# Performance work log

Hardware: AMD Instinct MI355X
Metric: run time of the kernel (lower is better)

## Reference

```python
import jax, jax.numpy as jnp
from jax import lax

D_MODEL = 4096
BATCH = 4
SEQ = 2048
DEPTH = 2

PLE_DIM = 256
N_BRANCHES = 3
BRANCH_WIDTH = D_MODEL // 2
GMLP_CHUNK = 128
GMLP_GROUPS = 8
SWA_HEAD_DIM = 64
SWA_Q_HEADS = BRANCH_WIDTH // SWA_HEAD_DIM
SWA_KV_HEADS = 4
SWA_WINDOW = 128
SWA_BLOCK = 128
ROT_DIM = SWA_HEAD_DIM // 4
ROPE_THETA = 500000.0
MLSTM_HEADS = 4
MLSTM_V_DIM = BRANCH_WIDTH // MLSTM_HEADS
MLSTM_QK_DIM = MLSTM_V_DIM // 2
MLSTM_CHUNK = 64
GATE_SOFTCAP = 15.0
NORM_EPS = 1e-6
NEG_INF = -1e30

SPLIT_SIZES = (
    BRANCH_WIDTH, BRANCH_WIDTH, BRANCH_WIDTH,
    SWA_Q_HEADS * SWA_HEAD_DIM, SWA_KV_HEADS * SWA_HEAD_DIM,
    SWA_KV_HEADS * SWA_HEAD_DIM, BRANCH_WIDTH,
    MLSTM_HEADS * MLSTM_QK_DIM, MLSTM_HEADS * MLSTM_QK_DIM,
    MLSTM_HEADS * MLSTM_V_DIM, MLSTM_HEADS, MLSTM_HEADS,
    BRANCH_WIDTH, BRANCH_WIDTH,
    N_BRANCHES * D_MODEL,
)
N_IN = sum(SPLIT_SIZES)


def rms_norm(x, g):
    xf = x.astype(jnp.float32)
    y = xf * lax.rsqrt(jnp.mean(xf * xf, axis=-1, keepdims=True) + NORM_EPS)
    return (y * g.astype(jnp.float32)).astype(x.dtype)


def layer_norm(x, g, b):
    xf = x.astype(jnp.float32)
    mu = jnp.mean(xf, axis=-1, keepdims=True)
    var = jnp.mean(jnp.square(xf - mu), axis=-1, keepdims=True)
    y = (xf - mu) * lax.rsqrt(var + NORM_EPS)
    return (y * g.astype(jnp.float32) + b.astype(jnp.float32)).astype(x.dtype)


def softcap(z):
    return GATE_SOFTCAP * jnp.tanh(z / GATE_SOFTCAP)


def apply_partial_rope(t, cos, sin):
    half = ROT_DIM // 2
    t1 = t[..., :half].astype(jnp.float32)
    t2 = t[..., half:ROT_DIM].astype(jnp.float32)
    rot = jnp.concatenate([t1 * cos - t2 * sin, t2 * cos + t1 * sin], axis=-1).astype(t.dtype)
    return jnp.concatenate([rot, t[..., ROT_DIM:]], axis=-1)


def gmlp_branch(u, v, ln_g, ln_b, ws, bs):
    B, S, W = v.shape
    nc = S // GMLP_CHUNK
    u = jax.nn.gelu(u, approximate=False)
    v = layer_norm(jax.nn.gelu(v, approximate=False), ln_g, ln_b)
    vg = v.reshape(B, nc, GMLP_CHUNK, GMLP_GROUPS, W // GMLP_GROUPS)
    w_causal = jnp.tril(ws)
    mixed = jnp.einsum('gts,bnsgc->bntgc', w_causal, vg) + bs.T[None, None, :, :, None]
    return u * mixed.reshape(B, S, W)


def swa_branch(q, k, v, sinks, cos, sin):
    B, S, _ = q.shape
    G = SWA_Q_HEADS // SWA_KV_HEADS
    nb = S // SWA_BLOCK
    q = apply_partial_rope(q.reshape(B, S, SWA_Q_HEADS, SWA_HEAD_DIM), cos, sin)
    k = apply_partial_rope(k.reshape(B, S, SWA_KV_HEADS, SWA_HEAD_DIM), cos, sin)
    v = v.reshape(B, S, SWA_KV_HEADS, SWA_HEAD_DIM)
    qb = q.reshape(B, nb, SWA_BLOCK, SWA_KV_HEADS, G, SWA_HEAD_DIM)

    def band(t):
        tp = jnp.pad(t, ((0, 0), (SWA_BLOCK, 0), (0, 0), (0, 0)))
        tp = tp.reshape(B, nb + 1, SWA_BLOCK, SWA_KV_HEADS, SWA_HEAD_DIM)
        return jnp.concatenate([tp[:, :-1], tp[:, 1:]], axis=2)

    kb, vb = band(k), band(v)
    s = jnp.einsum('bnqhgd,bnkhd->bnhgqk', qb, kb).astype(jnp.float32) * (SWA_HEAD_DIM ** -0.5)
    qi = jnp.arange(SWA_BLOCK)[:, None]
    kj = jnp.arange(2 * SWA_BLOCK)[None, :]
    diff = qi + SWA_BLOCK - kj
    local = (diff >= 0) & (diff < SWA_WINDOW)
    not_pad = (jnp.arange(nb)[:, None, None] > 0) | (kj >= SWA_BLOCK)[None]
    mask = local[None] & not_pad
    s = jnp.where(mask[None, :, None, None], s, NEG_INF)
    sink = sinks.astype(jnp.float32).reshape(SWA_KV_HEADS, G)[None, None, :, :, None, None]
    sink = jnp.broadcast_to(sink, s.shape[:-1] + (1,))
    probs = jax.nn.softmax(jnp.concatenate([s, sink], axis=-1), axis=-1)[..., :-1]
    o = jnp.einsum('bnhgqk,bnkhd->bnqhgd', probs.astype(v.dtype), vb)
    return o.reshape(B, S, SWA_Q_HEADS * SWA_HEAD_DIM)


def mlstm_chunkwise(q, k, v, ig, lf):
    B, S, H, dk = q.shape
    dv = v.shape[-1]
    L = MLSTM_CHUNK
    nc = S // L

    def to_chunks(t):
        if t.ndim == 4:
            return t.reshape(B, nc, L, H, t.shape[-1]).transpose(1, 0, 3, 2, 4)
        return t.reshape(B, nc, L, H).transpose(1, 0, 3, 2)

    causal = jnp.tril(jnp.ones((L, L), dtype=bool))

    def step(carry, xs):
        C, n, m = carry
        qc, kc, vc, ic, fc = xs
        b = jnp.cumsum(fc, axis=-1)
        log_d = b[..., :, None] - b[..., None, :] + ic[..., None, :]
        log_d = jnp.where(causal, log_d, NEG_INF)
        m_inter = b + m[..., None]
        m_t = jnp.maximum(m_inter, jnp.max(log_d, axis=-1))
        s = jnp.einsum('bhqd,bhkd->bhqk', qc, kc) * jnp.exp(log_d - m_t[..., None])
        a = jnp.exp(m_inter - m_t)
        num = jnp.einsum('bhqk,bhkv->bhqv', s, vc) + a[..., None] * jnp.einsum('bhqd,bhdv->bhqv', qc, C)
        den = jnp.sum(s, axis=-1) + a * jnp.einsum('bhqd,bhd->bhq', qc, n)
        h = num / jnp.maximum(jnp.abs(den), jnp.exp(-m_t))[..., None]
        g = b[..., -1]
        w_log = g[..., None] - b + ic
        m_new = jnp.maximum(g + m, jnp.max(w_log, axis=-1))
        w = jnp.exp(w_log - m_new[..., None])
        decay = jnp.exp(g + m - m_new)
        C = decay[..., None, None] * C + jnp.einsum('bhl,bhld,bhlv->bhdv', w, kc, vc)
        n = decay[..., None] * n + jnp.einsum('bhl,bhld->bhd', w, kc)
        return (C, n, m_new), h

    init = (jnp.zeros((B, H, dk, dv), jnp.float32), jnp.zeros((B, H, dk), jnp.float32),
            jnp.zeros((B, H), jnp.float32))
    _, hs = lax.scan(step, init, (to_chunks(q), to_chunks(k), to_chunks(v), to_chunks(ig), to_chunks(lf)))
    return hs.transpose(1, 0, 3, 2, 4).reshape(B, S, H, dv)


def mlstm_branch(q, k, v, i_pre, f_pre, o_pre, ib, fb, norm_g):
    B, S, _ = q.shape
    qf = q.reshape(B, S, MLSTM_HEADS, MLSTM_QK_DIM).astype(jnp.float32) * (MLSTM_QK_DIM ** -0.5)
    kf = k.reshape(B, S, MLSTM_HEADS, MLSTM_QK_DIM).astype(jnp.float32)
    vf = v.reshape(B, S, MLSTM_HEADS, MLSTM_V_DIM).astype(jnp.float32)
    ig = softcap(i_pre.astype(jnp.float32) + ib.astype(jnp.float32))
    lf = jax.nn.log_sigmoid(softcap(f_pre.astype(jnp.float32) + fb.astype(jnp.float32)))
    h = mlstm_chunkwise(qf, kf, vf, ig, lf)
    h = h * lax.rsqrt(jnp.mean(h * h, axis=-1, keepdims=True) + NORM_EPS)
    h = h.reshape(B, S, MLSTM_HEADS * MLSTM_V_DIM) * norm_g.astype(jnp.float32)
    return h.astype(o_pre.dtype) * jax.nn.sigmoid(o_pre)


def split_columns(proj):
    idx, acc = [], 0
    for sz in SPLIT_SIZES[:-1]:
        acc += sz
        idx.append(acc)
    return jnp.split(proj, idx, axis=-1)


def hybrid_layer(x, p_l, cos, sin, norm_pre, w_in, gmlp_ln_g, gmlp_ln_b, gmlp_ws, gmlp_bs,
                 attn_sinks, mlstm_ib, mlstm_fb, mlstm_norm_g, w_branch, w_out, norm_post,
                 ple_proj, ple_norm, ple_gate):
    B, S, D = x.shape
    h = rms_norm(x, norm_pre)
    proj = jnp.einsum('bsd,dn->bsn', h, w_in)
    (a_u, a_v, a_z, b_q, b_k, b_v, b_z,
     c_q, c_k, c_v, c_i, c_f, c_o, c_z, gates) = split_columns(proj)
    y_a = gmlp_branch(a_u, a_v, gmlp_ln_g, gmlp_ln_b, gmlp_ws, gmlp_bs) * jax.nn.silu(a_z)
    y_b = swa_branch(b_q, b_k, b_v, attn_sinks, cos, sin) * jax.nn.silu(b_z)
    y_c = mlstm_branch(c_q, c_k, c_v, c_i, c_f, c_o, mlstm_ib, mlstm_fb, mlstm_norm_g) * jax.nn.silu(c_z)
    ys = jnp.stack([y_a, y_b, y_c], axis=2)
    br = jnp.einsum('bsjc,jcd->bsjd', ys, w_branch)
    g = jax.nn.sigmoid(gates.reshape(B, S, N_BRANCHES, D))
    mixed = jnp.sum(g * br, axis=2)
    x = x + rms_norm(jnp.einsum('bsd,de->bse', mixed, w_out), norm_post)
    e = rms_norm(jnp.einsum('bsp,pd->bsd', p_l, ple_proj), ple_norm)
    x = x + jax.nn.sigmoid(jnp.einsum('bsd,de->bse', x, ple_gate)) * e
    return x


def setup_inputs(seed: int = 0) -> dict:
    key = jax.random.key(seed)
    ks = jax.random.split(key, 20)

    def nrm(k, shape, scale):
        return jax.random.normal(k, shape, jnp.float32) * scale

    x = nrm(ks[0], (BATCH, SEQ, D_MODEL), 1.0)
    p = nrm(ks[1], (DEPTH, BATCH, SEQ, PLE_DIM), 1.0)
    start = jax.random.randint(ks[2], (BATCH, 1), 0, 4096, dtype=jnp.int32)
    positions = start + jnp.arange(SEQ, dtype=jnp.int32)[None, :]
    norm_pre = 1.0 + nrm(ks[3], (DEPTH, D_MODEL), 0.05)
    w_in = nrm(ks[4], (DEPTH, D_MODEL, N_IN), D_MODEL ** -0.5)
    gmlp_ln_g = 1.0 + nrm(ks[5], (DEPTH, BRANCH_WIDTH), 0.05)
    gmlp_ln_b = nrm(ks[6], (DEPTH, BRANCH_WIDTH), 0.02)
    gmlp_ws = nrm(ks[7], (DEPTH, GMLP_GROUPS, GMLP_CHUNK, GMLP_CHUNK), GMLP_CHUNK ** -0.5)
    gmlp_bs = 1.0 + nrm(ks[8], (DEPTH, GMLP_GROUPS, GMLP_CHUNK), 0.05)
    attn_sinks = nrm(ks[9], (DEPTH, SWA_Q_HEADS), 0.5)
    mlstm_ib = nrm(ks[10], (DEPTH, MLSTM_HEADS), 0.1)
    mlstm_fb = jnp.linspace(3.0, 6.0, MLSTM_HEADS, dtype=jnp.float32)[None, :] + nrm(ks[11], (DEPTH, MLSTM_HEADS), 0.1)
# ... rest of the reference not shown
```

## Files before the change

### kernel.hip

```cpp
#include <hip/hip_runtime.h>
#include <cstdio>
#include <cstdint>

#define LAS __attribute__((address_space(3)))
#define GAS __attribute__((address_space(1)))
typedef unsigned short bf16_t;
typedef short bf16x8 __attribute__((ext_vector_type(8)));
typedef float f32x4 __attribute__((ext_vector_type(4)));
typedef float f32x2 __attribute__((ext_vector_type(2)));
typedef unsigned u32x4 __attribute__((ext_vector_type(4)));
typedef unsigned u32x2 __attribute__((ext_vector_type(2)));

typedef GAS float gfloat; typedef GAS bf16_t gbf16; typedef GAS int gint; typedef GAS char gchar; typedef GAS unsigned char guchar; typedef GAS unsigned gunsigned;
typedef GAS f32x4 gf32x4; typedef GAS f32x2 gf32x2; typedef GAS u32x4 gu32x4; typedef GAS u32x2 gu32x2;
constexpr int M_ROWS = 8192, SEQ = 2048, DM = 4096, BW = 2048, NLAYER = 2;
constexpr int N_IN = 31240, IF_COL = 14848;
constexpr int NT_IN = 123;
constexpr int N_IN_T = NT_IN * 256;
constexpr float NORM_EPS = 1e-6f;

__device__ __forceinline__ unsigned cvt_pk_bf16(float lo, float hi) { unsigned r; asm("v_cvt_pk_bf16_f32 %0, %1, %2" : "=v"(r) : "v"(lo), "v"(hi)); return r; }
__device__ __forceinline__ float bf_lo(unsigned w) { return __uint_as_float(w << 16); }
__device__ __forceinline__ float bf_hi(unsigned w) { return __uint_as_float(w & 0xffff0000u); }
__device__ __forceinline__ float bf1(bf16_t b) { return __uint_as_float(((unsigned)b) << 16); }
// ... 41 lines not shown
    const unsigned G = gridDim.x * gridDim.y * gridDim.z;
    unsigned sum, cnt, mine, sp = 0u;
    for (;;) {
        sum = 0u; cnt = 0u; mine = 0u;
#pragma unroll
        for (unsigned j = 0; j < 16; ++j) { const unsigned c = xb_ld(&bar[XB_XCNT(j)]); sum += c; cnt += (c > 0u) ? 1u : 0u; mine = (j == x) ? c : mine; }
        if (sum == G) break;
        __builtin_amdgcn_s_sleep(1);
        if ((++sp & 255u) == 0u) { if (xb_ld(&bar[XB_TMO])) break; if (sp > XB_SPIN_CAP) { atomicAdd(&bar[XB_TMO], 1u); break; } }
    }
    nloc = mine > 0u ? mine : 1u; nx = cnt > 0u ? cnt : 1u;
}
__device__ __forceinline__ void xcd_barrier(const XcdBarrier& b) {
    asm volatile("s_waitcnt vmcnt(0)" ::: "memory");
    __syncthreads();
    if (threadIdx.x == 0) {
        unsigned* bar = b.bar;
        __builtin_amdgcn_s_waitcnt(0);
        unsigned nloc = b.st[0], nx = b.st[1];
        if (nloc == 0u) { xcd_barrier_complete(bar, b.x, nloc, nx); b.st[0] = nloc; b.st[1] = nx; }
        const unsigned old = xb_add(&bar[XB_XSUB(b.x)], 1u);
        const unsigned gen = old / nloc;
        if (old + 1u == (gen + 1u) * nloc) {
            __builtin_amdgcn_fence(__ATOMIC_RELEASE, "agent");
            asm volatile("s_waitcnt vmcnt(0)" ::: "memory");
            const unsigned og = xb_add(&bar[XB_TOP], 1u);
            const unsigned tg = og / nx;
            if (og + 1u == (tg + 1u) * nx) xb_add(&bar[XB_TOPGEN], 1u);
            else XB_SPIN(xb_ld(&bar[XB_TOPGEN]) == tg, bar);
            __builtin_amdgcn_fence(__ATOMIC_ACQUIRE, "agent");
            xb_add(&bar[XB_XGEN(b.x)], 1u);
            asm volatile("s_waitcnt vmcnt(0)" ::: "memory");
        } else {
            XB_SPIN(xb_ld(&bar[XB_XGEN(b.x)]) == gen, bar);
            __builtin_amdgcn_fence(__ATOMIC_ACQUIRE, "agent");
            asm volatile("s_waitcnt vmcnt(0)" ::: "memory");
        }
    }
    __syncthreads();
}

#ifndef WGM_DEFAULT
#define WGM_DEFAULT 4
#endif
namespace pg8 {
constexpr int BM = 256, BK = 64, HALF = 128, HTB = HALF * BK * 2, STAGE_BYTES = 8 * HTB, NXCD = 8, WGM = WGM_DEFAULT;
__host__ __device__ __forceinline__ int lds_byte(int r, int c) { const int st = (r >> 4) * 2 + (c >> 5), rr = r & 15, cc = c & 31, ob = rr * 64 + cc * 2; return st * 1024 + (ob ^ (((ob >> 9) & 1) << 5)); }
__host__ __device__ __forceinline__ void stage_rc(int b, int& R, int& C) { const int st = b / 1024, sb = b % 1024, swz = sb ^ (((sb >> 9) & 1) << 5); R = (st >> 1) * 16 + swz / 64; C = (st & 1) * 32 + (swz % 64) / 2; }
__host__ __device__ __forceinline__ int perm32(int rho) { const int n = rho >> 4, i = rho & 15; return 8 * (i >> 2) + 4 * n + (i & 3); }

struct Unit { int pm, pn, seg; };

struct TileOrder {
    int nM, nN, nwg, G, c, wgm;
    __device__ __forceinline__ void init(int nM_, int nN_, int G_, int c_, int wgm_ = WGM) { nM = nM_; nN = nN_; nwg = nM * nN; G = G_; c = c_; wgm = wgm_; }
    __device__ __forceinline__ bool tile(int i, int& pm, int& pn) const {
        const long L = (long)i * G + c; if (L >= nwg) return false;
        int wgid = (int)L; { const int q = nwg / NXCD, r = nwg % NXCD, xcd = wgid % NXCD, off = wgid / NXCD; wgid = (xcd < r ? xcd * (q + 1) : r * (q + 1) + (xcd - r) * q) + off; }
        const int nig = wgm * nN, gid = wgid / nig, fm = gid * wgm, gsz = (nM - fm) < wgm ? (nM - fm) : wgm;
        pm = fm + ((wgid % nig) % gsz); pn = (wgid % nig) / gsz; return true;
    }
};
struct SchedPlain {
    TileOrder T; const gchar* A; const gchar* B; size_t astep, bstep;
    __device__ __forceinline__ bool next(int i, Unit& u) const { u.seg = 0; return T.tile(i, u.pm, u.pn); }
    __device__ __forceinline__ const gchar* a_ptr(const Unit& u) const { return A + (size_t)u.pm * astep; }
    __device__ __forceinline__ const gchar* b_ptr(const Unit& u) const { return B + (size_t)u.pn * bstep; }
};
struct SchedBranch {
    TileOrder T; const gchar* A; const gchar* B; size_t astep, bstep, aseg, bseg;
    __device__ __forceinline__ bool next(int i, Unit& u) const { const int t = i / 3; u.seg = i - 3 * t; return T.tile(t, u.pm, u.pn); }
    __device__ __forceinline__ const gchar* a_ptr(const Unit& u) const { return A + (size_t)u.seg * aseg + (size_t)u.pm * astep; }
    __device__ __forceinline__ const gchar* b_ptr(const Unit& u) const { return B + (size_t)u.seg * bseg + (size_t)u.pn * bstep; }
};

template <class Epi, class Sched>
__device__ __forceinline__ void gemm_phase(LAS unsigned char* lds, const int K, const int lda, const int ldb, const Sched& S, const Epi& E) {
    int tid = threadIdx.x; LAUNDER_V(tid);
    const int wid = __builtin_amdgcn_readfirstlane(tid >> 6), lane = tid & 63, wr = wid >> 2, wc = wid & 3, fr = lane & 15, fq = lane >> 4;
    const int nt = K / BK;
    unsigned voffA, voffB;
    { int R, C; stage_rc(tid * 16, R, C); const int Rb = Epi::PERM ? ((R & ~31) + perm32(R & 31)) : R;
      voffA = (unsigned)(R * lda + C) * 2u; voffB = (unsigned)(Rb * ldb + C) * 2u; }
    const unsigned qstepA = 64u * (unsigned)lda * 2u, qstepB = 64u * (unsigned)ldb * 2u;
    const size_t kstep = (size_t)(BK * 2);
    const size_t hstepA = (size_t)HALF * lda * 2, hstepB = (size_t)HALF * ldb * 2;
    const unsigned ldsw = (unsigned)wid * 1024u;
    const int aoff = lds_byte(wr * 64 + fr, fq * 8), boff = lds_byte(wc * 32 + fr, fq * 8);
#define PG8_SA(b, h) (((b) * 2 + (h)) * HTB)
#define PG8_SB(b, h) ((4 + (b) * 2 + (h)) * HTB)
#define PG8_STAGE(bufoff, gbase, voff) do { _Pragma("unroll") for (int _i = 0; _i < 2; ++_i) \
        __builtin_amdgcn_global_load_lds((const gunsigned*)((const gchar*)(gbase) + (size_t)_i * q##voff + (voff)), (LAS unsigned*)(lds + (bufoff) + ldsw + _i * 8192), 16, 0, 0); } while (0)
#define qvoffA qstepA
#define qvoffB qstepB
#define PG8_LDA(dst, b, h) do { _Pragma("unroll") for (int m = 0; m < 4; ++m) _Pragma("unroll") for (int k = 0; k < 2; ++k) dst[m][k] = *(const LAS bf16x8*)(lds + PG8_SA(b, h) + aoff + m * 2048 + k * 1024); } while (0)
#define PG8_LDB(dst, b, h) do { _Pragma("unroll") for (int n = 0; n < 2; ++n) _Pragma("unroll") for (int k = 0; k < 2; ++k) dst[n][k] = *(const LAS bf16x8*)(lds + PG8_SB(b, h) + boff + n * 2048 + k * 1024); } while (0)
#define PG8_MMA(ai, bj, At, Bt) do { __builtin_amdgcn_s_setprio(1); _Pragma("unroll") for (int m = 0; m < 4; ++m) _Pragma("unroll") for (int n = 0; n < 2; ++n) _Pragma("unroll") for (int k = 0; k < 2; ++k) \
        acc[ai][bj][m][n] = __builtin_amdgcn_mfma_f32_16x16x32_bf16(Bt[n][k], At[m][k], acc[ai][bj][m][n], 0, 0, 0); __builtin_amdgcn_s_setprio(0); } while (0)
#define PG8_WAIT_V(n) asm volatile("s_waitcnt vmcnt(" #n ")" ::: "memory")
#define PG8_WAIT_VR() do { if constexpr (Epi::NS == 16) asm volatile("s_waitcnt vmcnt(24)" ::: "memory"); else if constexpr (Epi::NS == 32) asm volatile("s_waitcnt vmcnt(40)" ::: "memory"); else asm volatile("s_waitcnt vmcnt(8)" ::: "memory"); } while (0)
#define PG8_WAIT_L(n) asm volatile("s_waitcnt lgkmcnt(" #n ")" ::: "memory")
#define PG8_BAR __builtin_amdgcn_s_barrier()
#define PG8_SCHED __builtin_amdgcn_sched_barrier(0)
    Unit cur, nxt; int ui = 0; bool relax_next = false;
    if (!S.next(0, cur)) return;
    f32x4 acc[2][2][4][2];
#pragma unroll
    for (int a = 0; a < 2; ++a)
#pragma unroll
        for (int b = 0; b < 2; ++b)
#pragma unroll
            for (int m = 0; m < 4; ++m)
#pragma unroll
// ... 210 lines not shown
        const int row0 = u.pm * BM + wr * 64 + fr, col0 = u.pn * BM + wc * 32 + 8 * fq; const int seg = u.seg;
#pragma unroll
        for (int ai = 0; ai < 2; ++ai)
#pragma unroll
            for (int m = 0; m < 4; ++m) {
                const int row = row0 + ai * HALF + m * 16; const gbf16* gp = G + (size_t)row * 12288 + seg * DM + col0;
#pragma unroll
                for (int bj = 0; bj < 2; ++bj) {
                    const u32x4 ga = *(const gu32x4*)(gp + bj * HALF);
                    float f[8] = {bf_lo(ga.x), bf_hi(ga.x), bf_lo(ga.y), bf_hi(ga.y), bf_lo(ga.z), bf_hi(ga.z), bf_lo(ga.w), bf_hi(ga.w)};
#pragma unroll
                    for (int j = 0; j < 8; ++j) f[j] = fmaxf(f[j], 1e-20f);
                    if (seg != 2) {
                        const u32x4 gb = *(const gu32x4*)(gp + DM + bj * HALF);
                        const float h[8] = {bf_lo(gb.x), bf_hi(gb.x), bf_lo(gb.y), bf_hi(gb.y), bf_lo(gb.z), bf_hi(gb.z), bf_lo(gb.w), bf_hi(gb.w)};
#pragma unroll
                        for (int j = 0; j < 8; ++j) f[j] = f[j] * __builtin_amdgcn_rcpf(fmaxf(h[j], 1e-20f));
                    }
                    f32x4 v0 = acc[ai][bj][m][0], v1 = acc[ai][bj][m][1];
                    v0 = v0 * (f32x4){f[0], f[1], f[2], f[3]}; v1 = v1 * (f32x4){f[4], f[5], f[6], f[7]};
                    if (seg != 2) { acc[ai][bj][m][0] = v0; acc[ai][bj][m][1] = v1; }
                    else { u32x4 w; w.x = cvt_pk_bf16(v0[0], v0[1]); w.y = cvt_pk_bf16(v0[2], v0[3]); w.z = cvt_pk_bf16(v1[0], v1[1]); w.w = cvt_pk_bf16(v1[2], v1[3]);
                        *(gu32x4*)(MIX + (size_t)row * DM + col0 + bj * HALF) = w; }
                }
                if (m == 3) asm volatile("" ::: "memory");
            }
    }
};
struct EpiSq {
    static constexpr bool PERM = true; static constexpr int NS = EPI_NS16;
    __device__ __forceinline__ bool relax(const Unit&) const { return true; }
    gbf16* O; gfloat* P;
    __device__ __forceinline__ bool keep(const Unit&) const { return false; }
    __device__ __forceinline__ void operator()(f32x4 (&acc)[2][2][4][2], const Unit& u, int wr, int wc, int fr, int fq) const {
        const int row0 = u.pm * BM + wr * 64 + fr, col0 = u.pn * BM + wc * 32 + 8 * fq;
#pragma unroll
        for (int ai = 0; ai < 2; ++ai)
#pragma unroll
            for (int m = 0; m < 4; ++m) {
                const int row = row0 + ai * HALF + m * 16; float q = 0.f;
#pragma unroll
                for (int bj = 0; bj < 2; ++bj) {
                    const f32x4 v0 = acc[ai][bj][m][0], v1 = acc[ai][bj][m][1];
                    q += (v0[0] * v0[0] + v0[1] * v0[1]) + (v0[2] * v0[2] + v0[3] * v0[3]) + (v1[0] * v1[0] + v1[1] * v1[1]) + (v1[2] * v1[2] + v1[3] * v1[3]);
                    u32x4 w; w.x = cvt_pk_bf16(v0[0], v0[1]); w.y = cvt_pk_bf16(v0[2], v0[3]); w.z = cvt_pk_bf16(v1[0], v1[1]); w.w = cvt_pk_bf16(v1[2], v1[3]);
                    if (O) *(gu32x4*)(O + (size_t)row * DM + col0 + bj * HALF) = w; else asm volatile("" :: "v"(w));
                }
                q += __shfl_xor(q, 16); q += __shfl_xor(q, 32);
                if (fq == 0) P[(size_t)row * 64 + u.pn * 4 + wc] = q;
            }
    }
};
struct EpiPle {
    static constexpr bool PERM = false; static constexpr int NS = EPI_NS32;
    __device__ __forceinline__ bool relax(const Unit&) const { return true; }
    const gfloat* XIN; gfloat* XOUT; gbf16* XB; const gbf16* OUT; const gbf16* ERAW; const gfloat* RSO; const gfloat* RSE; const gfloat* npost; const gfloat* pnorm; gfloat* SSQN; int last;
    __device__ __forceinline__ bool keep(const Unit&) const { return false; }
    __device__ __forceinline__ void operator()(f32x4 (&acc)[2][2][4][2], const Unit& u, int wr, int wc, int fr, int fq) const {
        const int row0 = u.pm * BM + wr * 64 + fr, col0 = u.pn * BM + wc * 32 + 4 * fq;
#pragma unroll
        for (int ai = 0; ai < 2; ++ai)
#pragma unroll
            for (int m = 0; m < 4; ++m) {
                const int row = row0 + ai * HALF + m * 16; const float rso = RSO[row], rse = RSE[row]; float q = 0.f; const size_t ro = (size_t)row * DM;
#pragma unroll
                for (int bj = 0; bj < 2; ++bj)
#pragma unroll
                    for (int n = 0; n < 2; ++n) {
                        const int col = col0 + bj * HALF + n * 16;
                        const f32x4 x = *(const gf32x4*)(XIN + ro + col); const u32x2 ob = *(const gu32x2*)(OUT + ro + col), eb = *(const gu32x2*)(ERAW + ro + col);
                        const f32x4 np = *(const gf32x4*)(npost + col), pn = *(const gf32x4*)(pnorm + col);
                        const f32x4 o = {bf_lo(ob.x), bf_hi(ob.x), bf_lo(ob.y), bf_hi(ob.y)}, e = {bf_lo(eb.x), bf_hi(eb.x), bf_lo(eb.y), bf_hi(eb.y)};
                        const f32x4 a = acc[ai][bj][m][n]; f32x4 r;
#pragma unroll
                        for (int j = 0; j < 4; ++j) { const float x1 = x[j] + o[j] * rso * np[j]; r[j] = x1 + fsigmoid(a[j]) * (e[j] * rse * pn[j]); q += r[j] * r[j]; }
                        *(gf32x4*)(XOUT + ro + col) = r;
                        if (!last) { u32x2 w; w.x = cvt_pk_bf16(r[0], r[1]); w.y = cvt_pk_bf16(r[2], r[3]); *(gu32x2*)(XB + ro + col) = w; }
                    }
                if (!last) { q += __shfl_xor(q, 16); q += __shfl_xor(q, 32); if (fq == 0) SSQN[(size_t)row * 64 + u.pn * 4 + wc] = q; }
                if (m & 1) asm volatile("" ::: "memory");
            }
    }
};
}

constexpr int LDS_BYTES = 147456;
constexpr int MISC_OFF = LDS_BYTES - 128;
constexpr int ARGS_OFF = LDS_BYTES - 512;
constexpr int NWAVES = 8, NTHREADS = 512;

struct Ctx {
    LAS unsigned char* lds; int tid, lane, wave, vcu, G, bx;
};

struct TrTile { const gfloat* W; const gfloat* kscale; gbf16* WT; int ldw, K; };
constexpr int TR_PER_LAYER = 3904 + 768 + 512 + 512 + 32;
__device__ __forceinline__ TrTile tr_decode(int it, const gfloat* w_in, const gfloat* norm_pre, const gfloat* w_branch, const gfloat* w_out, const gfloat* ple_gate, const gfloat* ple_proj, guchar* ws) {
    const int l = it / TR_PER_LAYER; int r = it - l * TR_PER_LAYER; TrTile t; int kt, ntile;
    if (r < 3904) { kt = r / 244; ntile = r - kt * 244; const int src = ntile < 116 ? ntile * 128 : ntile * 128 + 8;
        if (ntile < 16) ntile = 2 * ntile; else if (ntile < 32) ntile = ntile + 16; else if (ntile < 48) ntile = 2 * (ntile - 32) + 1;
        else if (ntile >= 116 && ntile < 132) ntile = 116 + 2 * (ntile - 116); else if (ntile >= 132 && ntile < 148) ntile = 116 + 2 * (ntile - 132) + 1;
        t.ldw = N_IN; t.K = DM; t.W = w_in + (size_t)l * DM * N_IN + (size_t)kt * 256 * N_IN + src; t.kscale = norm_pre + l * DM + kt * 256;
        t.WT = (gbf16*)(ws + WS_WIN + (size_t)l * SZ_WIN) + (size_t)ntile * 128 * DM + kt * 256; return t; }
    r -= 3904; t.kscale = nullptr; t.ldw = DM;
    if (r < 768) { const int j = r / 256; const int rr = r - j * 256; kt = rr / 32; ntile = rr - kt * 32; t.K = BW;
        t.W = w_branch + ((size_t)(l * 3 + j) * BW + (size_t)kt * 256) * DM + ntile * 128;
        t.WT = (gbf16*)(ws + WS_WBR + (size_t)l * SZ_WBR) + (size_t)j * DM * BW + (size_t)ntile * 128 * BW + kt * 256; return t; }
    r -= 768;
    if (r < 1024) { const int which = r / 512; const int rr = r - which * 512; kt = rr / 32; ntile = rr - kt * 32; t.K = DM;
        t.W = (which ? ple_gate : w_out) + ((size_t)l * DM + (size_t)kt * 256) * DM + ntile * 128;
        t.WT = (gbf16*)(ws + (which ? WS_WPG : WS_WOUT) + (size_t)l * SZ_WSQ) + (size_t)ntile * 128 * DM + kt * 256; return t; }
    r -= 1024; kt = r / 32; ntile = r - kt * 32; t.K = 256;
    t.W = ple_proj + ((size_t)l * 256 + (size_t)kt * 256) * DM + ntile * 128;
    t.WT = (gbf16*)(ws + WS_WPP + (size_t)l * SZ_WPP) + (size_t)ntile * 128 * 256 + kt * 256; return t;
}
__device__ __forceinline__ void tr_run(const Ctx& F, int it0, int it1, int sk0, int sk1, int me, int nw, const gfloat* w_in, const gfloat* norm_pre, const gfloat* w_branch,
                                       const gfloat* w_out, const gfloat* ple_gate, const gfloat* ple_proj, guchar* ws) {
    int tid = F.tid; LAUNDER_V(tid);
    {
        constexpr int RS = 264; const int NIT = it1 - it0 - (sk1 - sk0);
        const int c4 = tid & 31, kr = tid >> 5, kc = tid & 15;
        f32x4 va[16], vb[16]; float ka[16], kb[16]; TrTile ta, tb;
#define TR_LOAD(T_, V_, K_, IT_) do { T_ = tr_decode(it0 + (IT_) + (((it0 + (IT_)) >= sk0) ? (sk1 - sk0) : 0), w_in, norm_pre, w_branch, w_out, ple_gate, ple_proj, ws); \
        _Pragma("unroll") for (int i = 0; i < 16; ++i) { V_[i] = *(const gf32x4*)(T_.W + (size_t)(i * 16 + kr) * T_.ldw + 4 * c4); K_[i] = T_.kscale ? T_.kscale[i * 16 + kr] : 1.0f; } } while (0)
#define TR_PUT(V_, K_) do { _Pragma("unroll") for (int i = 0; i < 16; ++i) { const f32x4 a = V_[i] * K_[i]; u32x2 w; w.x = cvt_pk_bf16(a[0], a[1]); w.y = cvt_pk_bf16(a[2], a[3]); \
        *(LAS u32x2*)(F.lds + (i * 16 + kr) * RS + c4 * 8) = w; } } while (0)
#define TR_GET(WT_, K_) do { _Pragma("unroll") for (int q = 0; q < 4; ++q) _Pragma("unroll") for (int hh = 0; hh < 2; ++hh) { const int n = 32 * q + (tid >> 4), kq = kc + 16 * hh; \
        const LAS bf16_t* s = (const LAS bf16_t*)(F.lds + (8 * kq) * RS + 2 * n); unsigned e[8]; \
        _Pragma("unroll") for (int j = 0; j < 8; ++j) e[j] = s[j * (RS / 2)]; \
        u32x4 o; o.x = e[0] | (e[1] << 16); o.y = e[2] | (e[3] << 16); o.z = e[4] | (e[5] << 16); o.w = e[6] | (e[7] << 16); \
        *(gu32x4*)(WT_ + (size_t)n * K_ + 8 * kq) = o; } } while (0)
        int it = me;
        if (it < NIT) TR_LOAD(ta, va, ka, it);
        if (it + nw < NIT) TR_LOAD(tb, vb, kb, it + nw);
        while (it < NIT) {
            { TR_PUT(va, ka); __syncthreads(); gbf16* wt = ta.WT; const int kk = ta.K;
              if (it + 2 * nw < NIT) TR_LOAD(ta, va, ka, it + 2 * nw);
              TR_GET(wt, kk); __syncthreads(); }
            it += nw; if (it >= NIT) break;
            { TR_PUT(vb, kb); __syncthreads(); gbf16* wt = tb.WT; const int kk = tb.K;
              if (it + 2 * nw < NIT) TR_LOAD(tb, vb, kb, it + 2 * nw);
              TR_GET(wt, kk); __syncthreads(); }
            it += nw;
        }
#undef TR_LOAD
#undef TR_PUT
#undef TR_GET
    }
}
constexpr int TR_DEFER0 = TR_PER_LAYER + 3904 + 768, TR_DEFER1 = TR_DEFER0 + 1024;
__device__ __forceinline__ void p0_prologue(const Ctx& F, const gfloat* x, const gfloat* p, const gint* positions, const gfloat* norm_pre, const gfloat* w_in, const gfloat* w_branch,
                                            const gfloat* w_out, const gfloat* ple_gate, const gfloat* ple_proj, guchar* ws) {
    int tid = F.tid; LAUNDER_V(tid);
    tr_run(F, 0, NLAYER * TR_PER_LAYER, TR_DEFER0, TR_DEFER1, F.vcu, F.G, w_in, norm_pre, w_branch, w_out, ple_gate, ple_proj, ws);
    const int gt = F.vcu * NTHREADS + tid, NGT = F.G * NTHREADS;
    for (int i = gt; i < NLAYER * 256 * DM; i += NGT) { const int l = i / (256 * DM), rr = (i / DM) & 255, k = i & (DM - 1);
        float val = 0.f; if (rr < 8) val = w_in[(size_t)l * DM * N_IN + (size_t)k * N_IN + IF_COL + rr] * norm_pre[l * DM + k];
        ((gbf16*)(ws + WS_WIN + (size_t)l * SZ_WIN))[(size_t)(122 * 256 + rr) * DM + k] = (bf16_t)(cvt_pk_bf16(val, 0.f) & 0xffffu); }
    for (int i = gt; i < NLAYER * M_ROWS * 256 / 4; i += NGT) { const f32x4 a = ((const gf32x4*)p)[i]; u32x2 w; w.x = cvt_pk_bf16(a[0], a[1]); w.y = cvt_pk_bf16(a[2], a[3]); ((gu32x2*)(ws + WS_PB))[i] = w; }
    for (int i = gt; i < M_ROWS * 8; i += NGT) { const int row = i >> 3, j = i & 7; const float inv = powf(500000.0f, -(float)j * 0.125f); const float ang = (float)positions[row] * inv;
        gfloat* cs = (gfloat*)(ws + WS_CS) + (size_t)row * 16; cs[j] = cosf(ang); cs[8 + j] = sinf(ang); }
    { const int gw = F.vcu * NWAVES + F.wave, NGW = F.G * NWAVES;
      for (int m = gw; m < M_ROWS; m += NGW) { const gf32x4* xr = (const gf32x4*)(x + (size_t)m * DM) + F.lane; gu32x2* o = (gu32x2*)(ws + WS_XB + (size_t)m * DM * 2) + F.lane; float s = 0.f;
#pragma unroll
          for (int j = 0; j < 16; ++j) { const f32x4 a = xr[64 * j]; s += (a[0] * a[0] + a[1] * a[1]) + (a[2] * a[2] + a[3] * a[3]); u32x2 w; w.x = cvt_pk_bf16(a[0], a[1]); w.y = cvt_pk_bf16(a[2], a[3]); o[64 * j] = w; }
          s = wave_sum(s); if (F.lane == 0) ((gfloat*)(ws + WS_SSQ0))[m] = s; } }
}

__device__ __forceinline__ u32x2 pack4(const f32x4 v) { u32x2 w; w.x = cvt_pk_bf16(v[0], v[1]); w.y = cvt_pk_bf16(v[2], v[3]); return w; }
__device__ __forceinline__ bf16x8 mk_frag(const u32x2 lo, const u32x2 hi) { const u32x4 t = {lo.x, lo.y, hi.x, hi.y}; return __builtin_bit_cast(bf16x8, t); }
__device__ __forceinline__ bf16x8 frag_const(unsigned w) { const u32x4 t = {w, w, w, w}; return __builtin_bit_cast(bf16x8, t); }

constexpr int GM_WL = 0, GM_VT = 34816, GM_ST = 104448, GM_RS = 272;
__device__ __forceinline__ void gmlp_unit(const Ctx& F, int b, int n, int g, guchar* ws, const gfloat* ln_g, const gfloat* ln_b, const gfloat* wsp, const gfloat* bsp) {
    int tid = F.tid; LAUNDER_V(tid); const int lane = tid & 63, w = F.wave, r16 = lane & 15, q4 = lane >> 4;
    const int row0 = b * SEQ + n * 128, c0 = g * 256;
    const gbf16* AU = (const gbf16*)(ws + WS_AU); const gbf16* AV = (const gbf16*)(ws + WS_AV); const gbf16* AZ = (const gbf16*)(ws + WS_AZ); gbf16* YA = (gbf16*)(ws + WS_YA);
    if (tid < 128) { const gf32x2* pp = (const gf32x2*)(ws + WS_LNP) + (size_t)(row0 + tid) * 32; float s = 0.f, q = 0.f;
#pragma unroll 8
        for (int j = 0; j < 32; ++j) { const f32x2 t = pp[j]; s += t.x; q += t.y; }
        const float mu = s * (1.0f / BW); const float var = fmaxf(q * (1.0f / BW) - mu * mu, 0.f);
        *(LAS f32x2*)(F.lds + GM_ST + tid * 8) = (f32x2){mu, rsqrtf(var + NORM_EPS)}; }
#pragma unroll
    for (int k = 0; k < 8; ++k) { const int item = tid + 512 * k, t = item >> 5, ch = item & 31;
        f32x4 a = *(const gf32x4*)(wsp + ((size_t)(g * 128 + t)) * 128 + 4 * ch);
#pragma unroll
        for (int e = 0; e < 4; ++e) if (4 * ch + e > t) a[e] = 0.f;
        *(LAS u32x2*)(F.lds + GM_WL + t * GM_RS + ch * 8) = pack4(a); }
    __syncthreads();
#pragma unroll
    for (int k = 0; k < 8; ++k) { const int item = tid + 512 * k, s = item & 127, ch = item >> 7;
        const u32x4 raw = *(const gu32x4*)(AV + (size_t)(row0 + s) * BW + c0 + 8 * ch);
        const f32x4 g0 = *(const gf32x4*)(ln_g + c0 + 8 * ch), g1 = *(const gf32x4*)(ln_g + c0 + 8 * ch + 4), b0 = *(const gf32x4*)(ln_b + c0 + 8 * ch), b1 = *(const gf32x4*)(ln_b + c0 + 8 * ch + 4);
        const f32x2 st = *(const LAS f32x2*)(F.lds + GM_ST + s * 8);
        const float xv[8] = {bf_lo(raw.x), bf_hi(raw.x), bf_lo(raw.y), bf_hi(raw.y), bf_lo(raw.z), bf_hi(raw.z), bf_lo(raw.w), bf_hi(raw.w)};
        const float gg[8] = {g0[0], g0[1], g0[2], g0[3], g1[0], g1[1], g1[2], g1[3]}, bb[8] = {b0[0], b0[1], b0[2], b0[3], b1[0], b1[1], b1[2], b1[3]};
#pragma unroll
        for (int i = 0; i < 8; ++i) { const float y = (xv[i] - st.x) * st.y * gg[i] + bb[i];
            *(LAS bf16_t*)(F.lds + GM_VT + (8 * ch + i) * GM_RS + 2 * s) = (bf16_t)(cvt_pk_bf16(y, 0.f) & 0xffffu); } }
    __syncthreads();
    f32x4 acc[2][8];
#pragma unroll
    for (int m = 0; m < 2; ++m)
// ... 278 lines not shown
          for (int i = 0; i < 2; ++i) { \
        _Pragma("unroll") \
              for (int dt = 0; dt < 2; ++dt) *(LAS u32x2*)(F.lds + ML_CT + (16 * dt + r16) * ML_RS + (32 * w + 16 * i + 4 * q4) * 2) = pack4(st[i][dt]); \
              if (r16 == 0) *(LAS u32x2*)(F.lds + ML_CT + 32 * ML_RS + (32 * w + 16 * i + 4 * q4) * 2) = pack4(st[i][2]); } } \
        for (int rp_ = 0; rp_ < ML_RWR; ++rp_) if (c + 1 < 32) ML_WRITE(kbn, vwn, gpn, WQ_, WK_, WV_); \
        __syncthreads(); \
    } while (0)
    for (int c2 = 0; c2 < 32; ++c2) { ML_STEP(c2, qra, kra, vra, qra, kra, vra); }
#undef ML_LOAD
#undef ML_GLOAD
#undef ML_GPREP
#undef ML_WRITE
#undef ML_STEP
}

__device__ __forceinline__ void p2b_finalize(const Ctx& F, guchar* ws) {
    int lane = F.lane; LAUNDER_V(lane); const int gw = F.vcu * NWAVES + F.wave, NGW = F.G * NWAVES;
    const gbf16* NUM = (const gbf16*)(ws + WS_NUM); gbf16* YC = (gbf16*)(ws + WS_YA) + (size_t)2 * M_ROWS * BW;
    for (int m = gw; m < M_ROWS; m += NGW) {
        float s = ((const gfloat*)(ws + WS_SSQC))[(size_t)m * 64 + lane];
        s += __shfl_xor(s, 1); s += __shfl_xor(s, 2); s += __shfl_xor(s, 4); s += __shfl_xor(s, 8);
        const float dn = ((const gfloat*)(ws + WS_DN))[(size_t)m * 4 + (lane >> 4)];
        const float inv = 1.0f / dn; const float sc = inv * rsqrtf(s * (1.0f / 512.0f) * inv * inv + NORM_EPS);
#pragma unroll
        for (int it = 0; it < 4; ++it) { const float f = __shfl(sc, 16 * it); const size_t o = (size_t)m * BW + (size_t)(it * 64 + lane) * 8;
            const u32x4 nb = *(const gu32x4*)(NUM + o); u32x4 y;
            y.x = cvt_pk_bf16(bf_lo(nb.x) * f, bf_hi(nb.x) * f); y.y = cvt_pk_bf16(bf_lo(nb.y) * f, bf_hi(nb.y) * f);
            y.z = cvt_pk_bf16(bf_lo(nb.z) * f, bf_hi(nb.z) * f); y.w = cvt_pk_bf16(bf_lo(nb.w) * f, bf_hi(nb.w) * f);
            *(gu32x4*)(YC + o) = y; }
    }
}
__device__ __forceinline__ void p5b_ssq(const Ctx& F, guchar* ws) {
    int lane = F.lane; LAUNDER_V(lane); const int gw = F.vcu * NWAVES + F.wave, NGW = F.G * NWAVES;
    for (int m = gw; m < M_ROWS; m += NGW) { const float s = wave_sum(((const gfloat*)(ws + WS_XSP))[(size_t)m * 64 + lane]); if (lane == 0) ((gfloat*)(ws + WS_CTL + CTL_SSQ1))[m] = s; }
}
__device__ __forceinline__ void p4b_x1(const Ctx& F, guchar* ws, const gfloat* npost) {
    int lane = F.lane; LAUNDER_V(lane); const int gw = F.vcu * NWAVES + F.wave, NGW = F.G * NWAVES;
    const gbf16* OUT = (const gbf16*)(ws + WS_OUT); const gbf16* XB = (const gbf16*)(ws + WS_XB); gbf16* X1B = (gbf16*)(ws + WS_X1B);
    for (int m = gw; m < M_ROWS; m += NGW) {
        const float so = wave_sum(((const gfloat*)(ws + WS_OUTP))[(size_t)m * 64 + lane]), se = wave_sum(((const gfloat*)(ws + WS_ERP))[(size_t)m * 64 + lane]);
        const float rso = rsqrtf(so * (1.0f / DM) + NORM_EPS), rse = rsqrtf(se * (1.0f / DM) + NORM_EPS);
        if (lane == 0) { ((gfloat*)(ws + WS_RSO))[m] = rso; ((gfloat*)(ws + WS_RSE))[m] = rse; }
#pragma unroll
        for (int it = 0; it < 8; ++it) { const int c = (it * 64 + lane) * 8; const size_t o = (size_t)m * DM + c;
            const u32x4 xb = *(const gu32x4*)(XB + o), ob = *(const gu32x4*)(OUT + o); const f32x4 n0 = *(const gf32x4*)(npost + c), n1 = *(const gf32x4*)(npost + c + 4); u32x4 y;
            y.x = cvt_pk_bf16(bf_lo(xb.x) + bf_lo(ob.x) * rso * n0[0], bf_hi(xb.x) + bf_hi(ob.x) * rso * n0[1]);
            y.y = cvt_pk_bf16(bf_lo(xb.y) + bf_lo(ob.y) * rso * n0[2], bf_hi(xb.y) + bf_hi(ob.y) * rso * n0[3]);
            y.z = cvt_pk_bf16(bf_lo(xb.z) + bf_lo(ob.z) * rso * n1[0], bf_hi(xb.z) + bf_hi(ob.z) * rso * n1[1]);
            y.w = cvt_pk_bf16(bf_lo(xb.w) + bf_lo(ob.w) * rso * n1[2], bf_hi(xb.w) + bf_hi(ob.w) * rso * n1[3]);
            *(gu32x4*)(X1B + o) = y; }
    }
}

#ifndef P1_WGM
#define P1_WGM 4
#endif
#ifndef REP_P0
#define REP_P0 1
#endif
#ifndef REP_P1
#define REP_P1 1
#endif
#ifndef REP_ML
#define REP_ML 1
#endif
#ifndef REP_SW
#define REP_SW 1
#endif
#ifndef REP_GM
#define REP_GM 1
#endif
#ifndef REP_P3
#define REP_P3 1
#endif
#ifndef REP_THIN
#define REP_THIN 1
#endif
#ifndef REP_BAR
#define REP_BAR 1
#endif
#ifndef REP_P4
#define REP_P4 1
#endif
__device__ __forceinline__ unsigned long long arg_ld(LAS unsigned char* lds, int i) {
    unsigned a = (unsigned)(ARGS_OFF + 8 * i); asm volatile("" : "+v"(a));
    const volatile LAS unsigned* q = (const volatile LAS unsigned*)(lds + a);
    const unsigned lo = q[0], hi = q[1];
    return ((unsigned long long)(unsigned)__builtin_amdgcn_readfirstlane((int)hi) << 32) | (unsigned)__builtin_amdgcn_readfirstlane((int)lo);
}
struct Args { const void* in[19]; float* out; unsigned char* ws; };
static_assert(sizeof(Args) == 21 * 8, "no padding in Args");

__global__ void __launch_bounds__(NTHREADS, 2) fwd_kernel(Args args) {
    extern __shared__ __attribute__((aligned(16))) unsigned char lds_raw[];
    Ctx F; F.lds = (LAS unsigned char*)lds_raw; F.tid = threadIdx.x; F.lane = F.tid & 63; F.wave = __builtin_amdgcn_readfirstlane(F.tid >> 6);
    F.G = gridDim.x; F.bx = blockIdx.x; { const int bx = blockIdx.x; F.vcu = (F.G % 8 == 0) ? (bx % 8) * (F.G / 8) + bx / 8 : bx; }
    guchar* ws0 = (guchar*)args.ws;
#define WSL() ({ guchar* w_ = ws0; LAUNDER_S(w_); w_; })
    volatile LAS unsigned* MISC = (volatile LAS unsigned*)(F.lds + MISC_OFF);
    if (F.tid < 32) MISC[F.tid] = 0u;
    __syncthreads();
    const XcdBarrier bar = xcd_barrier_post((unsigned*)(ws0 + WS_CTL) + CW_BAR, MISC);

    if (F.tid < 19) ((LAS unsigned long long*)(F.lds + ARGS_OFF))[F.tid] = (unsigned long long)args.in[F.tid];
    if (F.tid == 19) ((LAS unsigned long long*)(F.lds + ARGS_OFF))[19] = (unsigned long long)args.out;
    __syncthreads();
#define ARGP(T, i) ((T)arg_ld(F.lds, (i)))

#define FL() ({ Ctx f_ = F; LAUNDER_S(f_.lds); LAUNDER_S(f_.wave); LAUNDER_S(f_.vcu); LAUNDER_S(f_.G); LAUNDER_S(f_.bx); f_; })
#ifndef SKIP_P0
    for (int rep_ = 0; rep_ < REP_P0; ++rep_) { const Ctx Fp = FL(); guchar* ws = WSL(); p0_prologue(FL(), ARGP(const gfloat*, 0), ARGP(const gfloat*, 1), ARGP(const gint*, 2), ARGP(const gfloat*, 3), ARGP(const gfloat*, 4), ARGP(const gfloat*, 13), ARGP(const gfloat*, 14), ARGP(const gfloat*, 18), ARGP(const gfloat*, 16), ws); }
#endif
    for (int rb_ = 0; rb_ < REP_BAR; ++rb_) xcd_barrier(bar);

    for (int l = 0; l < NLAYER; ++l) {
        const gfloat* xin = l == 0 ? ARGP(const gfloat*, 0) : (const gfloat*)ARGP(gfloat*, 19);
#ifndef SKIP_P1
        for (int rep_ = 0; rep_ < REP_P1; ++rep_) { const Ctx Fp = FL(); guchar* ws = WSL(); const gfloat* ssq = l == 0 ? (const gfloat*)(ws + WS_SSQ0) : (const gfloat*)(ws + WS_CTL + CTL_SSQ1); pg8::SchedPlain S; S.T.init(M_ROWS / 256, NT_IN, Fp.G, Fp.bx, P1_WGM); S.A = (const gchar*)(ws + WS_XB); S.B = (const gchar*)(ws + WS_WIN + (size_t)l * SZ_WIN);
          S.astep = (size_t)256 * DM * 2; S.bstep = (size_t)256 * DM * 2;
          pg8::EpiIn E{ssq, ws};
          pg8::gemm_phase<pg8::EpiIn, pg8::SchedPlain>(Fp.lds, DM, DM, DM, S, E); }
#ifdef PROBE_P1CHEAP
        { const Ctx Fp = FL(); guchar* ws = WSL(); pg8::SchedPlain S; S.T.init(M_ROWS / 256, NT_IN, Fp.G, Fp.bx); S.A = (const gchar*)(ws + WS_XB); S.B = (const gchar*)(ws + WS_WIN + (size_t)l * SZ_WIN);
          S.astep = (size_t)256 * DM * 2; S.bstep = (size_t)256 * DM * 2;
          pg8::EpiSq E{(gbf16*)(ws + WS_END), (gfloat*)(ws + WS_END + (size_t)M_ROWS * 31488 * 2)};
          pg8::gemm_phase<pg8::EpiSq, pg8::SchedPlain>(Fp.lds, DM, DM, DM, S, E); }
#endif
        { const Ctx Fq = FL(); const int nwg_ = (M_ROWS / 256) * NT_IN, rem_ = nwg_ % Fq.G;
          if (rem_ == 0 || Fq.bx >= rem_) { const int me = rem_ ? Fq.bx - rem_ : Fq.bx, nw = rem_ ? Fq.G - rem_ : Fq.G;
            { const Ctx Fp = FL(); guchar* ws = WSL(); pg8::SchedPlain S; S.T.init(M_ROWS / 256, DM / 256, nw, me); S.A = (const gchar*)(ws + WS_PB + (size_t)l * M_ROWS * 256 * 2); S.B = (const gchar*)(ws + WS_WPP + (size_t)l * SZ_WPP);
              S.astep = (size_t)256 * 256 * 2; S.bstep = (size_t)256 * 256 * 2;
              pg8::EpiSq E{(gbf16*)(ws + WS_ERAW), (gfloat*)(ws + WS_ERP)};
              pg8::gemm_phase<pg8::EpiSq, pg8::SchedPlain>(Fp.lds, 256, 256, 256, S, E); }
            if (l == 0) tr_run(FL(), TR_DEFER0, TR_DEFER1, 0x7fffffff, 0x7fffffff, me, nw, ARGP(const gfloat*, 4), ARGP(const gfloat*, 3), ARGP(const gfloat*, 13), ARGP(const gfloat*, 14), ARGP(const gfloat*, 18), ARGP(const gfloat*, 16), WSL()); } }
#endif
        for (int rb_ = 0; rb_ < REP_BAR; ++rb_) xcd_barrier(bar);
#ifndef SKIP_ML
        for (int rep_ = 0; rep_ < REP_ML; ++rep_) { const Ctx Fp = FL(); guchar* ws = WSL(); for (int u = Fp.vcu; u < 256; u += Fp.G) mlstm_unit(Fp, u >> 6, (u >> 4) & 3, u & 15, ws, ARGP(const gfloat*, 10) + l * 4, ARGP(const gfloat*, 11) + l * 4, ARGP(const gfloat*, 12) + l * BW); }
#endif
#ifndef SKIP_SW
        for (int rep_ = 0; rep_ < REP_SW; ++rep_) { const Ctx Fp = FL(); guchar* ws = WSL(); for (int u = Fp.vcu; u < 256; u += Fp.G) swa_unit(Fp, u >> 6, (u >> 2) & 15, u & 3, ws, ARGP(const gfloat*, 9) + l * 32); }
#endif
#ifndef SKIP_GM
        for (int rep_ = 0; rep_ < REP_GM; ++rep_) { const Ctx Fp = FL(); guchar* ws = WSL(); for (int u = Fp.vcu; u < 512; u += Fp.G) gmlp_unit(Fp, u >> 7, (u >> 3) & 15, u & 7, ws, ARGP(const gfloat*, 5) + l * BW, ARGP(const gfloat*, 6) + l * BW, ARGP(const gfloat*, 7) + (size_t)l * 8 * 128 * 128, ARGP(const gfloat*, 8) + l * 8 * 128); }
#endif
        for (int rb_ = 0; rb_ < REP_BAR; ++rb_) xcd_barrier(bar);
#ifndef SKIP_P2B
        for (int rep_ = 0; rep_ < REP_THIN; ++rep_) p2b_finalize(FL(), WSL());
#endif
        for (int rb_ = 0; rb_ < REP_BAR; ++rb_) xcd_barrier(bar);
#ifndef PROBE_NOSTORE
#define PROBE_NOSTORE 0
#endif
#ifdef PROBE_K1024
        for (int rep_ = 0; rep_ < 4; ++rep_) { const Ctx Fp = FL(); guchar* ws = WSL(); pg8::SchedPlain S; S.T.init(M_ROWS / 256, DM / 256, Fp.G, Fp.bx); S.A = (const gchar*)(ws + WS_YA); S.B = (const gchar*)(ws + WS_WOUT + (size_t)l * SZ_WSQ);
          S.astep = (size_t)256 * DM * 2; S.bstep = (size_t)256 * DM * 2;
          pg8::EpiSq E{PROBE_NOSTORE ? (gbf16*)nullptr : (gbf16*)(ws + WS_END), (gfloat*)(ws + WS_END + (size_t)M_ROWS * 31488 * 2)};
          pg8::gemm_phase<pg8::EpiSq, pg8::SchedPlain>(Fp.lds, 1024, DM, DM, S, E); }
#endif
#ifdef PROBE_P3CHEAP
        { const Ctx Fp = FL(); guchar* ws = WSL(); pg8::SchedBranch S; S.T.init(M_ROWS / 256, DM / 256, Fp.G, Fp.bx); S.A = (const gchar*)(ws + WS_YA); S.B = (const gchar*)(ws + WS_WBR + (size_t)l * SZ_WBR);
          S.astep = (size_t)256 * BW * 2; S.bstep = (size_t)256 * BW * 2; S.aseg = SZ_ROWS_BW; S.bseg = (size_t)DM * BW * 2;
          pg8::EpiSq E{(gbf16*)(ws + WS_END), (gfloat*)(ws + WS_END + (size_t)M_ROWS * 31488 * 2)};
          pg8::gemm_phase<pg8::EpiSq, pg8::SchedBranch>(Fp.lds, BW, BW, BW, S, E); }
#endif
#ifndef SKIP_P3
        for (int rep_ = 0; rep_ < REP_P3; ++rep_) { const Ctx Fp = FL(); guchar* ws = WSL(); pg8::SchedBranch S; S.T.init(M_ROWS / 256, DM / 256, Fp.G, Fp.bx); S.A = (const gchar*)(ws + WS_YA); S.B = (const gchar*)(ws + WS_WBR + (size_t)l * SZ_WBR);
          S.astep = (size_t)256 * BW * 2; S.bstep = (size_t)256 * BW * 2; S.aseg = SZ_ROWS_BW; S.bseg = (size_t)DM * BW * 2;
          pg8::EpiBranch E{(const gbf16*)(ws + WS_G), (gbf16*)(ws + WS_MIX)};
          pg8::gemm_phase<pg8::EpiBranch, pg8::SchedBranch>(Fp.lds, BW, BW, BW, S, E); }
#endif
// ... 51 lines not shown
```

Baseline: 6.197 ms.

## Widen PLE epilogue accesses via permuted layout, reverse transpose order, add tile rotation

The PLE epilogue switches to the permuted accumulator layout, so each lane handles 8 contiguous columns with 16-byte loads and stores instead of two 4-column groups. The deferred weight-transpose loop now walks its tiles in reverse order by default, which changes which tiles are still being read or written when neighbouring phases overlap. An optional per-XCD column rotation for the input GEMM tile order and a switch to disable the transpose deferral are added, both off by default. The wider accesses aim to cut memory instruction count in the epilogue, but they depend on PERM=true laying out the accumulators the way the new indexing assumes.

```diff
diff --git a/kernel.hip b/kernel.hip
--- a/kernel.hip
+++ b/kernel.hip
@@ -117,13 +117,13 @@
 struct Unit { int pm, pn, seg; };
 
 struct TileOrder {
-    int nM, nN, nwg, G, c, wgm;
-    __device__ __forceinline__ void init(int nM_, int nN_, int G_, int c_, int wgm_ = WGM) { nM = nM_; nN = nN_; nwg = nM * nN; G = G_; c = c_; wgm = wgm_; }
+    int nM, nN, nwg, G, c, wgm, rot;
+    __device__ __forceinline__ void init(int nM_, int nN_, int G_, int c_, int wgm_ = WGM, int rot_ = 0) { nM = nM_; nN = nN_; nwg = nM * nN; G = G_; c = c_; wgm = wgm_; rot = rot_; }
     __device__ __forceinline__ bool tile(int i, int& pm, int& pn) const {
         const long L = (long)i * G + c; if (L >= nwg) return false;
-        int wgid = (int)L; { const int q = nwg / NXCD, r = nwg % NXCD, xcd = wgid % NXCD, off = wgid / NXCD; wgid = (xcd < r ? xcd * (q + 1) : r * (q + 1) + (xcd - r) * q) + off; }
+        int wgid = (int)L; const int xcd = wgid % NXCD; { const int q = nwg / NXCD, r = nwg % NXCD, off = wgid / NXCD; wgid = (xcd < r ? xcd * (q + 1) : r * (q + 1) + (xcd - r) * q) + off; }
         const int nig = wgm * nN, gid = wgid / nig, fm = gid * wgm, gsz = (nM - fm) < wgm ? (nM - fm) : wgm;
-        pm = fm + ((wgid % nig) % gsz); pn = (wgid % nig) / gsz; return true;
+        pm = fm + ((wgid % nig) % gsz); pn = (wgid % nig) / gsz; if (rot) { pn += rot * xcd; pn -= (pn / nN) * nN; } return true;
     }
 };
 struct SchedPlain {
@@ -440,31 +440,33 @@
     }
 };
 struct EpiPle {
-    static constexpr bool PERM = false; static constexpr int NS = EPI_NS32;
+    static constexpr bool PERM = true; static constexpr int NS = EPI_NS32;
     __device__ __forceinline__ bool relax(const Unit&) const { return true; }
     const gfloat* XIN; gfloat* XOUT; gbf16* XB; const gbf16* OUT; const gbf16* ERAW; const gfloat* RSO; const gfloat* RSE; const gfloat* npost; const gfloat* pnorm; gfloat* SSQN; int last;
     __device__ __forceinline__ bool keep(const Unit&) const { return false; }
     __device__ __forceinline__ void operator()(f32x4 (&acc)[2][2][4][2], const Unit& u, int wr, int wc, int fr, int fq) const {
-        const int row0 = u.pm * BM + wr * 64 + fr, col0 = u.pn * BM + wc * 32 + 4 * fq;
+        const int row0 = u.pm * BM + wr * 64 + fr, col0 = u.pn * BM + wc * 32 + 8 * fq;
 #pragma unroll
         for (int ai = 0; ai < 2; ++ai)
 #pragma unroll
             for (int m = 0; m < 4; ++m) {
                 const int row = row0 + ai * HALF + m * 16; const float rso = RSO[row], rse = RSE[row]; float q = 0.f; const size_t ro = (size_t)row * DM;
 #pragma unroll
-                for (int bj = 0; bj < 2; ++bj)
-#pragma unroll
-                    for (int n = 0; n < 2; ++n) {
-                        const int col = col0 + bj * HALF + n * 16;
-                        const f32x4 x = *(const gf32x4*)(XIN + ro + col); const u32x2 ob = *(const gu32x2*)(OUT + ro + col), eb = *(const gu32x2*)(ERAW + ro + col);
-                        const f32x4 np = *(const gf32x4*)(npost + col), pn = *(const gf32x4*)(pnorm + col);
-                        const f32x4 o = {bf_lo(ob.x), bf_hi(ob.x), bf_lo(ob.y), bf_hi(ob.y)}, e = {bf_lo(eb.x), bf_hi(eb.x), bf_lo(eb.y), bf_hi(eb.y)};
-                        const f32x4 a = acc[ai][bj][m][n]; f32x4 r;
-#pragma unroll
-                        for (int j = 0; j < 4; ++j) { const float x1 = x[j] + o[j] * rso * np[j]; r[j] = x1 + fsigmoid(a[j]) * (e[j] * rse * pn[j]); q += r[j] * r[j]; }
-                        *(gf32x4*)(XOUT + ro + col) = r;
-                        if (!last) { u32x2 w; w.x = cvt_pk_bf16(r[0], r[1]); w.y = cvt_pk_bf16(r[2], r[3]); *(gu32x2*)(XB + ro + col) = w; }
-                    }
+                for (int bj = 0; bj < 2; ++bj) {
+                    const int col = col0 + bj * HALF;
+                    const f32x4 xa = *(const gf32x4*)(XIN + ro + col), xb = *(const gf32x4*)(XIN + ro + col + 4); const u32x4 ob = *(const gu32x4*)(OUT + ro + col), eb = *(const gu32x4*)(ERAW + ro + col);
+                    const f32x4 npa = *(const gf32x4*)(npost + col), npb = *(const gf32x4*)(npost + col + 4), pna = *(const gf32x4*)(pnorm + col), pnb = *(const gf32x4*)(pnorm + col + 4);
+                    const float x[8] = {xa[0], xa[1], xa[2], xa[3], xb[0], xb[1], xb[2], xb[3]};
+                    const float o[8] = {bf_lo(ob.x), bf_hi(ob.x), bf_lo(ob.y), bf_hi(ob.y), bf_lo(ob.z), bf_hi(ob.z), bf_lo(ob.w), bf_hi(ob.w)};
+                    const float e8[8] = {bf_lo(eb.x), bf_hi(eb.x), bf_lo(eb.y), bf_hi(eb.y), bf_lo(eb.z), bf_hi(eb.z), bf_lo(eb.w), bf_hi(eb.w)};
+                    const float np[8] = {npa[0], npa[1], npa[2], npa[3], npb[0], npb[1], npb[2], npb[3]}, pn[8] = {pna[0], pna[1], pna[2], pna[3], pnb[0], pnb[1], pnb[2], pnb[3]};
+                    const f32x4 a0 = acc[ai][bj][m][0], a1 = acc[ai][bj][m][1]; const float a[8] = {a0[0], a0[1], a0[2], a0[3], a1[0], a1[1], a1[2], a1[3]};
+                    float r[8];
+#pragma unroll
+                    for (int j = 0; j < 8; ++j) { const float x1 = x[j] + o[j] * rso * np[j]; r[j] = x1 + fsigmoid(a[j]) * (e8[j] * rse * pn[j]); q += r[j] * r[j]; }
+                    *(gf32x4*)(XOUT + ro + col) = (f32x4){r[0], r[1], r[2], r[3]}; *(gf32x4*)(XOUT + ro + col + 4) = (f32x4){r[4], r[5], r[6], r[7]};
+                    if (!last) { u32x4 w; w.x = cvt_pk_bf16(r[0], r[1]); w.y = cvt_pk_bf16(r[2], r[3]); w.z = cvt_pk_bf16(r[4], r[5]); w.w = cvt_pk_bf16(r[6], r[7]); *(gu32x4*)(XB + ro + col) = w; }
+                }
                 if (!last) { q += __shfl_xor(q, 16); q += __shfl_xor(q, 32); if (fq == 0) SSQN[(size_t)row * 64 + u.pn * 4 + wc] = q; }
                 if (m & 1) asm volatile("" ::: "memory");
             }
@@ -502,6 +504,9 @@
     t.W = ple_proj + ((size_t)l * 256 + (size_t)kt * 256) * DM + ntile * 128;
     t.WT = (gbf16*)(ws + WS_WPP + (size_t)l * SZ_WPP) + (size_t)ntile * 128 * 256 + kt * 256; return t;
 }
+#ifndef TR_REVERSE
+#define TR_REVERSE 1
+#endif
 __device__ __forceinline__ void tr_run(const Ctx& F, int it0, int it1, int sk0, int sk1, int me, int nw, const gfloat* w_in, const gfloat* norm_pre, const gfloat* w_branch,
                                        const gfloat* w_out, const gfloat* ple_gate, const gfloat* ple_proj, guchar* ws) {
     int tid = F.tid; LAUNDER_V(tid);
@@ -509,7 +514,7 @@
         constexpr int RS = 264; const int NIT = it1 - it0 - (sk1 - sk0);
         const int c4 = tid & 31, kr = tid >> 5, kc = tid & 15;
         f32x4 va[16], vb[16]; float ka[16], kb[16]; TrTile ta, tb;
-#define TR_LOAD(T_, V_, K_, IT_) do { T_ = tr_decode(it0 + (IT_) + (((it0 + (IT_)) >= sk0) ? (sk1 - sk0) : 0), w_in, norm_pre, w_branch, w_out, ple_gate, ple_proj, ws); \
+#define TR_LOAD(T_, V_, K_, IT_) do { const int ir_ = TR_REVERSE ? (NIT - 1 - (IT_)) : (IT_); T_ = tr_decode(it0 + ir_ + (((it0 + ir_) >= sk0) ? (sk1 - sk0) : 0), w_in, norm_pre, w_branch, w_out, ple_gate, ple_proj, ws); \
         _Pragma("unroll") for (int i = 0; i < 16; ++i) { V_[i] = *(const gf32x4*)(T_.W + (size_t)(i * 16 + kr) * T_.ldw + 4 * c4); K_[i] = T_.kscale ? T_.kscale[i * 16 + kr] : 1.0f; } } while (0)
 #define TR_PUT(V_, K_) do { _Pragma("unroll") for (int i = 0; i < 16; ++i) { const f32x4 a = V_[i] * K_[i]; u32x2 w; w.x = cvt_pk_bf16(a[0], a[1]); w.y = cvt_pk_bf16(a[2], a[3]); \
         *(LAS u32x2*)(F.lds + (i * 16 + kr) * RS + c4 * 8) = w; } } while (0)
@@ -536,7 +541,10 @@
 #undef TR_GET
     }
 }
-constexpr int TR_DEFER0 = TR_PER_LAYER + 3904 + 768, TR_DEFER1 = TR_DEFER0 + 1024;
+#ifndef TR_NODEFER
+#define TR_NODEFER 0
+#endif
+constexpr int TR_DEFER0 = TR_PER_LAYER + 3904 + 768, TR_DEFER1 = TR_DEFER0 + (TR_NODEFER ? 0 : 1024);
 __device__ __forceinline__ void p0_prologue(const Ctx& F, const gfloat* x, const gfloat* p, const gint* positions, const gfloat* norm_pre, const gfloat* w_in, const gfloat* w_branch,
                                             const gfloat* w_out, const gfloat* ple_gate, const gfloat* ple_proj, guchar* ws) {
     int tid = F.tid; LAUNDER_V(tid);
@@ -921,6 +929,9 @@
     }
 }
 
+#ifndef P1_ROT
+#define P1_ROT 0
+#endif
 #ifndef P1_WGM
 #define P1_WGM 4
 #endif
@@ -985,7 +996,7 @@
     for (int l = 0; l < NLAYER; ++l) {
         const gfloat* xin = l == 0 ? ARGP(const gfloat*, 0) : (const gfloat*)ARGP(gfloat*, 19);
 #ifndef SKIP_P1
-        for (int rep_ = 0; rep_ < REP_P1; ++rep_) { const Ctx Fp = FL(); guchar* ws = WSL(); const gfloat* ssq = l == 0 ? (const gfloat*)(ws + WS_SSQ0) : (const gfloat*)(ws + WS_CTL + CTL_SSQ1); pg8::SchedPlain S; S.T.init(M_ROWS / 256, NT_IN, Fp.G, Fp.bx, P1_WGM); S.A = (const gchar*)(ws + WS_XB); S.B = (const gchar*)(ws + WS_WIN + (size_t)l * SZ_WIN);
+        for (int rep_ = 0; rep_ < REP_P1; ++rep_) { const Ctx Fp = FL(); guchar* ws = WSL(); const gfloat* ssq = l == 0 ? (const gfloat*)(ws + WS_SSQ0) : (const gfloat*)(ws + WS_CTL + CTL_SSQ1); pg8::SchedPlain S; S.T.init(M_ROWS / 256, NT_IN, Fp.G, Fp.bx, P1_WGM, P1_ROT); S.A = (const gchar*)(ws + WS_XB); S.B = (const gchar*)(ws + WS_WIN + (size_t)l * SZ_WIN);
           S.astep = (size_t)256 * DM * 2; S.bstep = (size_t)256 * DM * 2;
           pg8::EpiIn E{ssq, ws};
           pg8::gemm_phase<pg8::EpiIn, pg8::SchedPlain>(Fp.lds, DM, DM, DM, S, E); }
```

After: 6.167 ms. No clear change (-0.5%).
